# Kernel optimization log

Hardware: AMD Instinct MI355X
Metric: run time of the kernel (lower is better)

## Reference

```python
import jax
import jax.numpy as jnp
from jax import lax


D_MODEL = 1024
BATCH = 32
SEQ = 2048
DEPTH = 4

GRID_W = 64
CTX_LEN = 256
CONV_W = 256
GMLP_W = 256
GMLP_GROUPS = 4
CHUNK = 128
N_Q_HEADS = 8
N_KV_HEADS = 2
HEAD_DIM = 64
Q_PER_KV = N_Q_HEADS // N_KV_HEADS
ATTN_W = N_Q_HEADS * HEAD_DIM
KV_W = N_KV_HEADS * HEAD_DIM
WINDOW = 128
BLOCK = 128
ROPE_BASE = 10000.0
N_BRANCH = 3
D_FF = 2816
N_MOD = 9
EPS = 1e-6
NEG_INF = -1e30

OFF_CB = 0
OFF_CC = OFF_CB + CONV_W
OFF_CH = OFF_CC + CONV_W
OFF_GU = OFF_CH + CONV_W
OFF_GV = OFF_GU + GMLP_W
OFF_Q = OFF_GV + GMLP_W
OFF_K = OFF_Q + ATTN_W
OFF_V = OFF_K + KV_W
OFF_GATE = OFF_V + KV_W
PROJ_W = OFF_GATE + N_BRANCH * D_MODEL


def rmsnorm(x, g):
    xf = x.astype(jnp.float32)
    y = xf * lax.rsqrt(jnp.mean(xf * xf, axis=-1, keepdims=True) + EPS)
    return (y * g.astype(jnp.float32)).astype(x.dtype)


def layernorm(x, g, b):
    xf = x.astype(jnp.float32)
    mu = jnp.mean(xf, axis=-1, keepdims=True)
    var = jnp.mean(jnp.square(xf - mu), axis=-1, keepdims=True)
    y = (xf - mu) * lax.rsqrt(var + EPS)
    return (y * g.astype(jnp.float32) + b.astype(jnp.float32)).astype(x.dtype)


def ada_in(t, g, shift, scale):
    return rmsnorm(t, g) * (1 + scale) + shift


def swiglu(z, w_in, w_out):
    a, u = jnp.split(z @ w_in, 2, axis=-1)
    return (jax.nn.silu(a) * u) @ w_out


def short_conv(z, w):
    zp = jnp.pad(z, ((0, 0), (1, 1), (0, 0)))
    return zp[:, :-2] * w[0] + zp[:, 1:-1] * w[1] + zp[:, 2:] * w[2]


def chunk_mlp(u, v, ln_g, ln_b, ws, bs):
    b, n, _ = u.shape
    u = jax.nn.gelu(u)
    v = layernorm(jax.nn.gelu(v), ln_g, ln_b)
    vc = v.reshape(b, n // CHUNK, CHUNK, GMLP_GROUPS, GMLP_W // GMLP_GROUPS)
    s = jnp.einsum('gpq,bcqgd->bcpgd', ws, vc) + bs.T[None, None, :, :, None]
    return u * s.reshape(b, n, GMLP_W)


def axial_rope(n, dtype):
    rows = n // GRID_W
    r, col = jnp.meshgrid(jnp.arange(rows), jnp.arange(GRID_W), indexing='ij')
    r = r.reshape(-1).astype(jnp.float32)
    col = col.reshape(-1).astype(jnp.float32)
    half = HEAD_DIM // 2
    inv = ROPE_BASE ** (-jnp.arange(0, half, 2, dtype=jnp.float32) / half)
    ang_r = r[:, None] * inv[None, :]
    ang_c = col[:, None] * inv[None, :]
    ang = jnp.concatenate([ang_r, ang_r, ang_c, ang_c], axis=-1)
    return jnp.cos(ang).astype(dtype), jnp.sin(ang).astype(dtype)


def apply_rope(x, cos, sin):
    xs = x.reshape(x.shape[:-1] + (2, 2, HEAD_DIM // 4))
    rot = jnp.stack([-xs[..., 1, :], xs[..., 0, :]], axis=-2).reshape(x.shape)
    return x * cos[None, :, None, :] + rot * sin[None, :, None, :]


def head_q(proj, q_g):
    q = proj[..., OFF_Q:OFF_K].reshape(proj.shape[:2] + (N_Q_HEADS, HEAD_DIM))
    return rmsnorm(q, q_g)


def head_kv(pkv, k_g):
    shp = pkv.shape[:2] + (N_KV_HEADS, HEAD_DIM)
    k = rmsnorm(pkv[..., :KV_W].reshape(shp), k_g)
    v = pkv[..., KV_W:].reshape(shp)
    return k, v


def windowed_attention(q, k, v, kc, vc, sink):
    b, n = q.shape[:2]
    nb = n // BLOCK
    scale = HEAD_DIM ** -0.5
    qb = q.reshape(b, nb, BLOCK, N_KV_HEADS, Q_PER_KV, HEAD_DIM).transpose(1, 0, 2, 3, 4, 5)
    pad = ((0, 0), (BLOCK, BLOCK), (0, 0), (0, 0))
    kp = jnp.pad(k, pad).reshape(b, nb + 2, BLOCK, N_KV_HEADS, HEAD_DIM)
    vp = jnp.pad(v, pad).reshape(b, nb + 2, BLOCK, N_KV_HEADS, HEAD_DIM)

    def band(t):
        return jnp.concatenate([t[:, :-2], t[:, 1:-1], t[:, 2:]], axis=2).transpose(1, 0, 2, 3, 4)

    ks, vs = band(kp), band(vp)
    blk = jnp.arange(nb)[:, None, None]
    qpos = blk * BLOCK + jnp.arange(BLOCK)[None, :, None]
    kpos = blk * BLOCK - BLOCK + jnp.arange(3 * BLOCK)[None, None, :]
    mask = (jnp.abs(kpos - qpos) <= WINDOW) & (kpos >= 0) & (kpos < n)
    sink_l = sink.astype(jnp.float32).reshape(1, N_KV_HEADS, Q_PER_KV, 1, 1)
    n_band = 3 * BLOCK

    def one_block(args):
        qblk, kblk, vblk, m = args
        s_lat = jnp.einsum('bqhgd,bkhd->bhgqk', qblk, kblk).astype(jnp.float32) * scale
        s_lat = jnp.where(m[None, None, None], s_lat, NEG_INF)
        s_ctx = jnp.einsum('bqhgd,bkhd->bhgqk', qblk, kc).astype(jnp.float32) * scale
        s_snk = jnp.broadcast_to(sink_l, s_lat.shape[:-1] + (1,))
        p = jax.nn.softmax(jnp.concatenate([s_lat, s_ctx, s_snk], axis=-1), axis=-1)
        p_lat = p[..., :n_band].astype(vblk.dtype)
        p_ctx = p[..., n_band:-1].astype(vblk.dtype)
        return (jnp.einsum('bhgqk,bkhd->bqhgd', p_lat, vblk)
                + jnp.einsum('bhgqk,bkhd->bqhgd', p_ctx, vc))

    o = lax.map(one_block, (qb, ks, vs, mask))
    return o.transpose(1, 0, 2, 3, 4, 5).reshape(b, n, ATTN_W)


def context_attention(q, k, v, sink):
    b, n = q.shape[:2]
    scale = HEAD_DIM ** -0.5
    qg = q.reshape(b, n, N_KV_HEADS, Q_PER_KV, HEAD_DIM)
    s = jnp.einsum('bqhgd,bkhd->bhgqk', qg, k).astype(jnp.float32) * scale
    s_snk = jnp.broadcast_to(sink.astype(jnp.float32).reshape(1, N_KV_HEADS, Q_PER_KV, 1, 1), s.shape[:-1] + (1,))
    p = jax.nn.softmax(jnp.concatenate([s, s_snk], axis=-1), axis=-1)[..., :-1].astype(v.dtype)
    return jnp.einsum('bhgqk,bkhd->bqhgd', p, v).reshape(b, n, ATTN_W)


def mixer_merge(proj, y_attn, conv_w, ln_g, ln_b, ws, bs, b_gate, w_bc, w_bg, w_ba, w_o):
    y_conv = proj[..., OFF_CB:OFF_CC] * short_conv(proj[..., OFF_CC:OFF_CH] * proj[..., OFF_CH:OFF_GU], conv_w)
    y_gmlp = chunk_mlp(proj[..., OFF_GU:OFF_GV], proj[..., OFF_GV:OFF_Q], ln_g, ln_b, ws, bs)
    gates = jax.nn.sigmoid(proj[..., OFF_GATE:].reshape(proj.shape[:2] + (N_BRANCH, D_MODEL)) + b_gate)
    merged = (gates[..., 0, :] * (y_conv @ w_bc)
              + gates[..., 1, :] * (y_gmlp @ w_bg)
              + gates[..., 2, :] * (y_attn @ w_ba))
    return merged @ w_o


def setup_inputs(seed: int = 0) -> dict:
    key = jax.random.key(seed)
    ks = jax.random.split(key, 24)

    def nrm(k, shape, scale):
        return jax.random.normal(k, shape, jnp.float32) * scale

    L = DEPTH
    return {
        'x': nrm(ks[0], (BATCH, SEQ, D_MODEL), 1.0),
        'c': nrm(ks[1], (BATCH, D_MODEL), 1.0),
        'ctx': nrm(ks[2], (BATCH, CTX_LEN, D_MODEL), 1.0),
        'c_ctx': nrm(ks[3], (D_MODEL,), 1.0),
        'w_mod': nrm(ks[4], (L, D_MODEL, N_MOD * D_MODEL), 0.5 * D_MODEL ** -0.5),
        'b_mod': nrm(ks[5], (L, N_MOD * D_MODEL), 0.02),
        'norm_g': 1.0 + nrm(ks[6], (L, 3, D_MODEL), 0.02),
        'ffn_w_in': nrm(ks[7], (L, 2, D_MODEL, 2 * D_FF), D_MODEL ** -0.5),
        'ffn_w_out': nrm(ks[8], (L, 2, D_FF, D_MODEL), D_FF ** -0.5),
        'w_in': nrm(ks[9], (L, D_MODEL, PROJ_W), D_MODEL ** -0.5),
        'b_gate': nrm(ks[10], (L, N_BRANCH, D_MODEL), 0.02),
        'conv_w': nrm(ks[11], (L, 3, CONV_W), 3 ** -0.5),
        'gmlp_ln_g': 1.0 + nrm(ks[12], (L, GMLP_W), 0.02),
        'gmlp_ln_b': nrm(ks[13], (L, GMLP_W), 0.02),
        'gmlp_ws': nrm(ks[14], (L, GMLP_GROUPS, CHUNK, CHUNK), CHUNK ** -0.5),
        'gmlp_bs': 1.0 + nrm(ks[15], (L, GMLP_GROUPS, CHUNK), 0.02),
        'q_norm_g': 1.0 + nrm(ks[16], (L, HEAD_DIM), 0.02),
        'k_norm_g': 1.0 + nrm(ks[17], (L, HEAD_DIM), 0.02),
        'attn_sink': nrm(ks[18], (L, N_Q_HEADS), 0.5),
        'w_branch_conv': nrm(ks[19], (L, CONV_W, D_MODEL), CONV_W ** -0.5),
        'w_branch_gmlp': nrm(ks[20], (L, GMLP_W, D_MODEL), GMLP_W ** -0.5),
        'w_branch_attn': nrm(ks[21], (L, ATTN_W, D_MODEL), ATTN_W ** -0.5),
        'w_out': nrm(ks[22], (L, D_MODEL, D_MODEL), D_MODEL ** -0.5),
    }


def reference(x, c, ctx, c_ctx, w_mod, b_mod, norm_g, ffn_w_in, ffn_w_out, w_in, b_gate, conv_w,
              gmlp_ln_g, gmlp_ln_b, gmlp_ws, gmlp_bs, q_norm_g, k_norm_g, attn_sink,
              w_branch_conv, w_branch_gmlp, w_branch_attn, w_out):
    bsz, n, _ = x.shape
    cos, sin = axial_rope(n, x.dtype)
    sc = jax.nn.silu(c)
    scc = jax.nn.silu(c_ctx)
    h, hc = x, ctx
    for l in range(DEPTH):
        last = l == DEPTH - 1
        mx = (sc @ w_mod[l] + b_mod[l]).reshape(bsz, 1, N_MOD, D_MODEL)
        mc = (scc @ w_mod[l] + b_mod[l]).reshape(N_MOD, D_MODEL)
        branch = (conv_w[l], gmlp_ln_g[l], gmlp_ln_b[l], gmlp_ws[l], gmlp_bs[l], b_gate[l],
                  w_branch_conv[l], w_branch_gmlp[l], w_branch_attn[l], w_out[l])

        h = h + 0.5 * mx[:, :, 2] * swiglu(ada_in(h, norm_g[l, 0], mx[:, :, 0], mx[:, :, 1]), ffn_w_in[l, 0], ffn_w_out[l, 0])
        hc = hc + 0.5 * mc[2] * swiglu(ada_in(hc, norm_g[l, 0], mc[0], mc[1]), ffn_w_in[l, 0], ffn_w_out[l, 0])

        zx = ada_in(h, norm_g[l, 1], mx[:, :, 3], mx[:, :, 4])
        zc = ada_in(hc, norm_g[l, 1], mc[3], mc[4])
        px = zx @ w_in[l]
        qx = apply_rope(head_q(px, q_norm_g[l]), cos, sin)
        kx, vx = head_kv(px[..., OFF_K:OFF_GATE], k_norm_g[l])
        kx = apply_rope(kx, cos, sin)
        if last:
            kc, vc = head_kv(zc @ w_in[l][:, OFF_K:OFF_GATE], k_norm_g[l])
        else:
            pc = zc @ w_in[l]
            kc, vc = head_kv(pc[..., OFF_K:OFF_GATE], k_norm_g[l])
        ya = windowed_attention(qx, kx, vx, kc, vc, attn_sink[l])
        h = h + mx[:, :, 5] * mixer_merge(px, ya, *branch)
        if not last:
            yc = context_attention(head_q(pc, q_norm_g[l]), kc, vc, attn_sink[l])
            hc = hc + mc[5] * mixer_merge(pc, yc, *branch)

        h = h + 0.5 * mx[:, :, 8] * swiglu(ada_in(h, norm_g[l, 2], mx[:, :, 6], mx[:, :, 7]), ffn_w_in[l, 1], ffn_w_out[l, 1])
        if not last:
            hc = hc + 0.5 * mc[8] * swiglu(ada_in(hc, norm_g[l, 2], mc[6], mc[7]), ffn_w_in[l, 1], ffn_w_out[l, 1])
    return h
```

## Files before the change

kernel.hip:

```cpp
#include <hip/hip_runtime.h>
#include <hip/hip_cooperative_groups.h>
#include <cstdio>
namespace cg = cooperative_groups;

#ifndef MK_SINGLE
#define MK_SINGLE 1
#endif

#define LAS __attribute__((address_space(3)))
typedef unsigned short bf16_t;
typedef short bf16x8 __attribute__((ext_vector_type(8)));
typedef short bf16x4 __attribute__((ext_vector_type(4)));
typedef float f32x4 __attribute__((ext_vector_type(4)));
typedef unsigned u32x4 __attribute__((ext_vector_type(4)));
typedef unsigned u32x2 __attribute__((ext_vector_type(2)));
typedef float f32x2 __attribute__((ext_vector_type(2)));

constexpr int D = 1024, NB = 32, SEQ = 2048, NL = 4, CTXL = 256, DFF = 2816, PROJ = 5120, NMOD = 9;
constexpr int T_LAT = NB * SEQ, T_CTX = NB * CTXL, T_ALL = T_LAT + T_CTX;
constexpr int NB0 = 14, NB1 = NB - NB0;
constexpr int U1 = NB0 * (SEQ + CTXL);
constexpr int TH_MAX = NB1 * (SEQ + CTXL);
__host__ __device__ __forceinline__ constexpr int part_nb(int s) { return s ? NB1 : NB0; }
__host__ __device__ __forceinline__ constexpr int part_lat(int s) { return part_nb(s) * SEQ; }
__host__ __device__ __forceinline__ constexpr int part_rows(int s) { return part_nb(s) * (SEQ + CTXL); }
__host__ __device__ __forceinline__ constexpr int part_u0(int s) { return s ? U1 : 0; }
constexpr int OFF_CB = 0, OFF_CC = 256, OFF_CH = 512, OFF_GU = 768, OFF_GV = 1024, OFF_Q = 1280, OFF_K = 1792, OFF_V = 1920, OFF_GATE = 2048;
constexpr float EPS = 1e-6f;
constexpr float LOG2E = 1.4426950408889634f;

enum { I_X = 0, I_C, I_CTX, I_CCTX, I_WMOD, I_BMOD, I_NORMG, I_FFNIN, I_FFNOUT, I_WIN, I_BGATE, I_CONVW, I_LNG, I_LNB, I_GWS, I_GBS, I_QG, I_KG, I_SINK, I_WBC, I_WBG, I_WBA, I_WOUT, N_IN };

constexpr size_t W_FIN0 = 0, W_FIN1 = 5767168, W_FOUT0 = 11534336, W_FOUT1 = 14417920, W_WIN = 17301504, W_WB = 22544384, W_WO = 23592960, W_GWS = 24641536, W_LAYER = 24707072;
constexpr size_t WS_WT = 0;
constexpr size_t WS_MOD = WS_WT + NL * W_LAYER * 2;
constexpr size_t WS_ROPE = WS_MOD + (size_t)NL * 33 * 9216 * 4;
constexpr size_t WS_HC = WS_ROPE + 8192;
constexpr size_t WS_A = WS_HC + (size_t)T_CTX * D * 4;
constexpr size_t WS_R1 = WS_A + (size_t)T_ALL * D * 2;
constexpr size_t WS_VTL = WS_R1 + (size_t)TH_MAX * PROJ * 2;
constexpr size_t WS_VTC = WS_VTL + (size_t)NB1 * 2 * 64 * 2048 * 2;
constexpr size_t WS_BAR = WS_VTC + (size_t)NB1 * 2 * 64 * 256 * 2;
constexpr size_t WS_H = WS_BAR + 16384;
constexpr size_t WS_END = WS_H + (size_t)T_ALL * D * 2;

constexpr int LDS_BYTES = 143360;
constexpr int N_PHASES = 1 + 17 * NL;

struct Params {
    const float* in[N_IN];
    float* out;
    unsigned char* ws;
    int ph_lo, ph_hi;
};

__device__ __forceinline__ unsigned cvt_pk_bf16(float lo, float hi) { unsigned r; asm volatile("v_cvt_pk_bf16_f32 %0, %1, %2" : "=v"(r) : "v"(lo), "v"(hi)); return r; }
__device__ __forceinline__ int tid_opaque() { int t = threadIdx.x; asm volatile("" : "+v"(t)); return t; }
__device__ __forceinline__ int bid_opaque() { int b = blockIdx.x; asm volatile("" : "+s"(b)); return b; }
__device__ __forceinline__ float bf_lo(unsigned w) { return __uint_as_float(w << 16); }
__device__ __forceinline__ float bf_hi(unsigned w) { return __uint_as_float(w & 0xffff0000u); }
__device__ __forceinline__ float fast_rcp(float x) { return __builtin_amdgcn_rcpf(x); }
__device__ __forceinline__ float fast_exp2(float x) { return __builtin_amdgcn_exp2f(x); }
__device__ __forceinline__ float sigmoidf_(float x) { return fast_rcp(1.0f + fast_exp2(-x * LOG2E)); }
__device__ __forceinline__ float siluf_(float x) { return x * sigmoidf_(x); }
__device__ __forceinline__ float gelu_tanh(float x) { const float z = 0.7978845608028654f * (x + 0.044715f * x * x * x); return x * sigmoidf_(2.0f * z); }
__device__ __forceinline__ float shx(float v, int m, int lane) { return __int_as_float(__builtin_amdgcn_ds_bpermute((lane ^ m) << 2, __float_as_int(v))); }
__device__ __forceinline__ float wave_sum(float v, int lane) {
    v += shx(v, 1, lane); v += shx(v, 2, lane); v += shx(v, 4, lane); v += shx(v, 8, lane); v += shx(v, 16, lane); v += shx(v, 32, lane); return v;
}
__device__ __forceinline__ void unpack8(const u32x4 w, float (&f)[8]) {
    f[0] = bf_lo(w.x); f[1] = bf_hi(w.x); f[2] = bf_lo(w.y); f[3] = bf_hi(w.y); f[4] = bf_lo(w.z); f[5] = bf_hi(w.z); f[6] = bf_lo(w.w); f[7] = bf_hi(w.w);
}
__device__ __forceinline__ u32x4 pack8(const float (&f)[8]) {
    u32x4 w; w.x = cvt_pk_bf16(f[0], f[1]); w.y = cvt_pk_bf16(f[2], f[3]); w.z = cvt_pk_bf16(f[4], f[5]); w.w = cvt_pk_bf16(f[6], f[7]); return w;
}

struct RowMap { size_t row0; int is_ctx; int modrow; };
__device__ __forceinline__ RowMap map_row(int u) {
    const int s = (u >= U1) ? 1 : 0, v = u - s * U1, latN = part_lat(s); RowMap r;
    if (v < latN) { r.row0 = (size_t)(s ? NB0 * SEQ : 0) + v; r.is_ctx = 0; r.modrow = (int)(r.row0 >> 11); }
    else { r.row0 = (size_t)(s ? NB0 * CTXL : 0) + (v - latN); r.is_ctx = 1; r.modrow = 32; }
    return r;
}

namespace pg8 {
constexpr int BM = 256, BK = 64, HALF = 128, HTB = HALF * BK * 2, STAGE_BYTES = 8 * HTB, NXCD = 8, WGM = 4;
__device__ __forceinline__ int lds_byte(int r, int c) { const int st = (r >> 4) * 2 + (c >> 5), rr = r & 15, cc = c & 31, ob = rr * 64 + cc * 2; return st * 1024 + (ob ^ (((ob >> 9) & 1) << 5)); }
__device__ __forceinline__ void stage_rc(int b, int& R, int& C) { const int st = b / 1024, sb = b % 1024, swz = sb ^ (((sb >> 9) & 1) << 5); R = (st >> 1) * 16 + swz / 64; C = (st & 1) * 32 + (swz % 64) / 2; }
__device__ __forceinline__ int perm32(int rho) { const int n = rho >> 4, i = rho & 15; return 8 * (i >> 2) + 4 * n + (i & 3); }

struct Unit { int pm, pn; };
struct Gemm { const bf16_t* A; int lda; const bf16_t* Bt; int ldb; int M, N, K; int skip_ctx; };

struct StaticOrder {
    int nM, nN, nwg, G, c, skip;
    __device__ void init(int M, int N, int G_, int c_, int skip_) { nM = M / BM; nN = N / BM; nwg = nM * nN; G = G_; c = c_; skip = skip_; }
    __device__ bool next(int i, Unit& u) const {
        const long L = (long)i * G + c; if (L >= nwg) return false;
        int wgid = (int)L; { const int q = nwg / NXCD, r = nwg % NXCD, xcd = wgid % NXCD, off = wgid / NXCD; wgid = (xcd < r ? xcd * (q + 1) : r * (q + 1) + (xcd - r) * q) + off; }
        const int nig = WGM * nN, gid = wgid / nig, fm = gid * WGM, gsz = (nM - fm) < WGM ? (nM - fm) : WGM;
        u.pm = fm + ((wgid % nig) % gsz); u.pn = (wgid % nig) / gsz; if (skip && u.pm >= NB0 * 8) u.pm += NB0; return true;
    }
};

template <class Epi>
__device__ __forceinline__ void gemm_phase(LAS unsigned char* lds, const Gemm g, const Epi& E) {
    const int tid = tid_opaque(), wid = __builtin_amdgcn_readfirstlane(tid >> 6), lane = tid & 63, wr = wid >> 2, wc = wid & 3, fr = lane & 15, fq = lane >> 4;
    const int K = g.K, nt = K / BK;
    StaticOrder S; S.init(g.M, g.N, (int)gridDim.x, bid_opaque(), g.skip_ctx);
    unsigned voffA[2], voffB[2];
#pragma unroll
    for (int i = 0; i < 2; ++i) { int R, C; stage_rc(tid * 16 + i * 8192, R, C); const int Rb = Epi::PERM ? ((R & ~31) + perm32(R & 31)) : R;
        voffA[i] = (unsigned)(R * g.lda + C) * 2u; voffB[i] = (unsigned)(Rb * g.ldb + C) * 2u; }
    const size_t kstep = (size_t)(BK * 2);
    const size_t hstepA = (size_t)HALF * g.lda * 2, hstepB = (size_t)HALF * g.ldb * 2;
    const size_t tstepA = 2 * hstepA, tstepB = 2 * hstepB;
    const unsigned ldsw = (unsigned)wid * 1024u;
    const int aoff = lds_byte(wr * 64 + fr, fq * 8), boff = lds_byte(wc * 32 + fr, fq * 8);
#define PG8_SA(b, h) (((b) * 2 + (h)) * HTB)
#define PG8_SB(b, h) ((4 + (b) * 2 + (h)) * HTB)
#define PG8_STAGE(bufoff, gbase, voff) do { _Pragma("unroll") for (int _i = 0; _i < 2; ++_i) \
        __builtin_amdgcn_global_load_lds((const unsigned*)((const char*)(gbase) + (voff)[_i]), (LAS unsigned*)(lds + (bufoff) + ldsw + _i * 8192), 16, 0, 0); } while (0)
#define PG8_LDA(dst, b, h) do { _Pragma("unroll") for (int m = 0; m < 4; ++m) _Pragma("unroll") for (int k = 0; k < 2; ++k) dst[m][k] = *(const LAS bf16x8*)(lds + PG8_SA(b, h) + aoff + m * 2048 + k * 1024); } while (0)
#define PG8_LDB(dst, b, h) do { _Pragma("unroll") for (int n = 0; n < 2; ++n) _Pragma("unroll") for (int k = 0; k < 2; ++k) dst[n][k] = *(const LAS bf16x8*)(lds + PG8_SB(b, h) + boff + n * 2048 + k * 1024); } while (0)
#define PG8_MMA(ai, bj, At, Bt) do { __builtin_amdgcn_s_setprio(1); _Pragma("unroll") for (int m = 0; m < 4; ++m) _Pragma("unroll") for (int n = 0; n < 2; ++n) _Pragma("unroll") for (int k = 0; k < 2; ++k) \
        acc[ai][bj][m][n] = __builtin_amdgcn_mfma_f32_16x16x32_bf16(Bt[n][k], At[m][k], acc[ai][bj][m][n], 0, 0, 0); __builtin_amdgcn_s_setprio(0); } while (0)
#define PG8_WAIT_V(n) asm volatile("s_waitcnt vmcnt(" #n ")" ::: "memory")
#define PG8_WAIT_L(n) asm volatile("s_waitcnt lgkmcnt(" #n ")" ::: "memory")
#define PG8_BAR __builtin_amdgcn_s_barrier()
#define PG8_SCHED __builtin_amdgcn_sched_barrier(0)
#define PG8_KLOOP(TB, TE) for (int t = (TB); t < (TE); t += 2) { \
// ... 98 lines not shown
                        h[n * 4 + j] = h2[0]; h[n * 4 + j + 1] = h2[1]; }
                *(u32x4*)(O + (size_t)(row0 + ai * HALF + m * 16) * DFF + col0) = pack8(h);
            }
    }
};
struct EpiBf16 {
    static constexpr bool PERM = true, MIDK = false;
    bf16_t* O; int ldc; const float* bias; int bias_col0;
    __device__ __forceinline__ void operator()(const f32x4 (&acc)[2][2][4][2], const Unit& u, int wr, int wc, int fr, int fq) const {
        const int row0 = u.pm * BM + wr * 64 + fr, col0 = u.pn * BM + wc * 32 + 8 * fq;
        const bool hb = (u.pn * BM >= bias_col0);
        f32x4 bv[2][2];
#pragma unroll
        for (int bj = 0; bj < 2; ++bj)
#pragma unroll
            for (int n = 0; n < 2; ++n) bv[bj][n] = hb ? *(const f32x4*)(bias + (col0 - bias_col0) + bj * HALF + 4 * n) : (f32x4){0.f, 0.f, 0.f, 0.f};
#pragma unroll
        for (int ai = 0; ai < 2; ++ai)
#pragma unroll
            for (int m = 0; m < 4; ++m) { bf16_t* rowp = O + (size_t)(row0 + ai * HALF + m * 16) * ldc + col0;
#pragma unroll
                for (int bj = 0; bj < 2; ++bj) { f32x4 v0 = acc[ai][bj][m][0] + bv[bj][0], v1 = acc[ai][bj][m][1] + bv[bj][1];
                    if (hb) {
#pragma unroll
                        for (int j = 0; j < 4; j += 2) {
                            const f32x2 c0 = (f32x2){fminf(fmaxf(v0[j], -30.f), 30.f), fminf(fmaxf(v0[j + 1], -30.f), 30.f)} * (-LOG2E);
                            const f32x2 c1 = (f32x2){fminf(fmaxf(v1[j], -30.f), 30.f), fminf(fmaxf(v1[j + 1], -30.f), 30.f)} * (-LOG2E);
                            const f32x2 e0 = (f32x2){fast_exp2(c0[0]), fast_exp2(c0[1])} + 1.0f, e1 = (f32x2){fast_exp2(c1[0]), fast_exp2(c1[1])} + 1.0f;
                            v0[j] = e0[0]; v0[j + 1] = e0[1]; v1[j] = e1[0]; v1[j + 1] = e1[1]; } }
                    u32x4 w; w.x = cvt_pk_bf16(v0[0], v0[1]); w.y = cvt_pk_bf16(v0[2], v0[3]); w.z = cvt_pk_bf16(v1[0], v1[1]); w.w = cvt_pk_bf16(v1[2], v1[3]);
                    *(u32x4*)(rowp + bj * HALF) = w; } }
    }
};
struct EpiResid {
    static constexpr bool PERM = true, MIDK = false;
    const float* x_lat; const float* x_ctx; bf16_t* hbuf; float* out; const float* mod; int gate_idx; float gscale; int tile0; int mode;
    template <int MODE> __device__ __forceinline__ void body(const f32x4 (&acc)[2][2][4][2], const Unit& u, int wr, int wc, int fr, int fq) const {
        const int urow0 = (tile0 + u.pm) * BM;
        const RowMap rm = map_row(urow0);
        const float* gp = mod + (size_t)rm.modrow * (NMOD * D) + gate_idx * D;
        const int rloc = wr * 64 + fr, col0 = u.pn * BM + wc * 32 + 8 * fq;
        const float* xs = (rm.is_ctx ? x_ctx : x_lat) + rm.row0 * D + col0;
        bf16_t* hb = hbuf + (size_t)urow0 * D + col0;
        float* ob = out + rm.row0 * D + col0;
        const bool st_ok = (MODE != 2) || !rm.is_ctx;
        constexpr int MG = (MODE == 0) ? 2 : 4;
#pragma unroll
        for (int bj = 0; bj < 2; ++bj) {
            const f32x4 g0 = *(const f32x4*)(gp + col0 + bj * HALF) * gscale, g1 = *(const f32x4*)(gp + col0 + bj * HALF + 4) * gscale;
#pragma unroll
            for (int ai = 0; ai < 2; ++ai)
#pragma unroll
                for (int mg = 0; mg < 4; mg += MG) {
                    f32x4 xf[MODE == 0 ? MG : 1][2]; u32x4 xw[MODE == 0 ? 1 : MG];
#pragma unroll
                    for (int mm = 0; mm < MG; ++mm) { const size_t ro = (size_t)(rloc + ai * HALF + (mg + mm) * 16) * D + bj * HALF;
                        if constexpr (MODE == 0) { xf[mm][0] = *(const f32x4*)(xs + ro); xf[mm][1] = *(const f32x4*)(xs + ro + 4); }
                        else xw[mm] = *(const u32x4*)(hb + ro); }
                    __builtin_amdgcn_sched_barrier(0);
#pragma unroll
                    for (int mm = 0; mm < MG; ++mm) { const int m = mg + mm; const size_t ro = (size_t)(rloc + ai * HALF + m * 16) * D + bj * HALF;
                        f32x4 x0, x1;
                        if constexpr (MODE == 0) { x0 = xf[mm][0]; x1 = xf[mm][1]; }
                        else { const u32x4 w = xw[mm]; x0 = (f32x4){bf_lo(w.x), bf_hi(w.x), bf_lo(w.y), bf_hi(w.y)}; x1 = (f32x4){bf_lo(w.z), bf_hi(w.z), bf_lo(w.w), bf_hi(w.w)}; }
                        const f32x4 y0 = x0 + g0 * acc[ai][bj][m][0], y1 = x1 + g1 * acc[ai][bj][m][1];
                        if constexpr (MODE == 2) { if (st_ok) { *(f32x4*)(ob + ro) = y0; *(f32x4*)(ob + ro + 4) = y1; } }
                        else { u32x4 w; w.x = cvt_pk_bf16(y0[0], y0[1]); w.y = cvt_pk_bf16(y0[2], y0[3]); w.z = cvt_pk_bf16(y1[0], y1[1]); w.w = cvt_pk_bf16(y1[2], y1[3]); *(u32x4*)(hb + ro) = w; }
                    }
                    __builtin_amdgcn_sched_barrier(0);
                }
        }
    }
    __device__ __forceinline__ void operator()(const f32x4 (&acc)[2][2][4][2], const Unit& u, int wr, int wc, int fr, int fq) const {
        if (mode == 1) body<1>(acc, u, wr, wc, fr, fq);
        else if (mode == 0) body<0>(acc, u, wr, wc, fr, fq);
        else body<2>(acc, u, wr, wc, fr, fq);
    }
};
struct EpiBranch {
    static constexpr bool PERM = true, MIDK = true;
    bf16_t* P;
    __device__ __forceinline__ u32x4 ld_raw(unsigned off) const { return *(const u32x4*)((const char*)P + (size_t)off * 2u); }
    __device__ __forceinline__ void to_e(const u32x4 w, float (&e)[8]) const { unpack8(w, e); }
    template <int WHICH> __device__ __forceinline__ void mid(f32x4 (&acc)[2][2][4][2], const Unit& u, int wr, int wc, int fr, int fq) const {
        unsigned base = (unsigned)(u.pm * BM + wr * 64 + fr) * PROJ + (unsigned)(u.pn * BM + wc * 32 + 8 * fq) + OFF_GATE + WHICH * D;
        asm volatile("" : "+v"(base));
#pragma unroll
        for (int ai = 0; ai < 2; ++ai)
#pragma unroll
            for (int mp = 0; mp < 2; ++mp) {
                u32x4 wa[2][2], wb[2][2];
#pragma unroll
                for (int mm = 0; mm < 2; ++mm)
#pragma unroll
                    for (int bj = 0; bj < 2; ++bj) { const unsigned o = base + (unsigned)(ai * HALF + (mp * 2 + mm) * 16) * PROJ + bj * HALF; wa[mm][bj] = ld_raw(o); wb[mm][bj] = ld_raw(o + D); }
                __builtin_amdgcn_sched_barrier(0);
#pragma unroll
                for (int mm = 0; mm < 2; ++mm)
#pragma unroll
                    for (int bj = 0; bj < 2; ++bj) { float ea[8], eb[8]; to_e(wa[mm][bj], ea); to_e(wb[mm][bj], eb);
#pragma unroll
                        for (int n = 0; n < 2; ++n)
#pragma unroll
                            for (int j = 0; j < 4; j += 2) { const f32x2 r2 = (f32x2){fast_rcp(ea[n * 4 + j]), fast_rcp(ea[n * 4 + j + 1])}, b2 = (f32x2){eb[n * 4 + j], eb[n * 4 + j + 1]};
                                const f32x2 v2 = (f32x2){acc[ai][bj][mp * 2 + mm][n][j], acc[ai][bj][mp * 2 + mm][n][j + 1]} * (b2 * r2);
                                acc[ai][bj][mp * 2 + mm][n][j] = v2[0]; acc[ai][bj][mp * 2 + mm][n][j + 1] = v2[1]; } }
                __builtin_amdgcn_sched_barrier(0);
            }
    }
// ... 98 lines not shown
            f32x4 a[5];
#pragma unroll
            for (int i = 0; i < 5; ++i) a[i] = (f32x4){0.f, 0.f, 0.f, 0.f};
            for (int k = 0; k < D; k += 16) {
                f32x4 w[16];
#pragma unroll
                for (int kk = 0; kk < 16; ++kk) w[kk] = *(const f32x4*)(wp + (size_t)(k + kk) * (NMOD * D));
#pragma unroll
                for (int i = 0; i < 5; ++i) { const int r = (i < 4) ? wid + 8 * i : 32;
#pragma unroll
                    for (int k4 = 0; k4 < 4; ++k4) { const f32x4 s4 = *(const LAS f32x4*)(sc + r * D + k + 4 * k4);
                        a[i] += s4[0] * w[4 * k4] + s4[1] * w[4 * k4 + 1] + s4[2] * w[4 * k4 + 2] + s4[3] * w[4 * k4 + 3]; } }
            }
            const f32x4 bv = *(const f32x4*)(p.in[I_BMOD] + (size_t)l * (NMOD * D) + n0);
#pragma unroll
            for (int i = 0; i < 5; ++i) { const int r = (i < 4) ? wid + 8 * i : 32; if (i < 4 || wid == 0) *(f32x4*)(MOD + ((size_t)l * 33 + r) * (NMOD * D) + n0) = a[i] + bv; }
        }
        __syncthreads();
    }
}

__device__ void phase_norm(const Params& p, int l, int j, bool from_inputs, bool skip_ctx) {
    const int tid = tid_opaque(), wid = tid >> 6, lane = tid & 63;
    bf16_t* A = (bf16_t*)(p.ws + WS_A);
    const bf16_t* hbuf = (const bf16_t*)(p.ws + WS_H);
    const float* MOD = (const float*)(p.ws + WS_MOD) + (size_t)l * 33 * (NMOD * D);
    const float* ng = p.in[I_NORMG] + ((size_t)l * 3 + j) * D;
    constexpr int NR = 4;
    for (int u = (bid_opaque() * 8 + wid) * NR; u < T_ALL; u += gridDim.x * 8 * NR) {
        const RowMap rm = map_row(u);
        if (skip_ctx && rm.is_ctx) continue;
        const float* sh = MOD + (size_t)rm.modrow * (NMOD * D) + (3 * j) * D; const float* sc = sh + D;
        f32x4 v[NR][4]; float ss[NR];
        if (from_inputs) { const float* x = (rm.is_ctx ? p.in[I_CTX] : p.in[I_X]) + rm.row0 * D;
#pragma unroll
            for (int rr = 0; rr < NR; ++rr)
#pragma unroll
                for (int i = 0; i < 4; ++i) v[rr][i] = *(const f32x4*)(x + rr * D + i * 256 + lane * 4);
        } else { const bf16_t* x = hbuf + (size_t)u * D;
#pragma unroll
            for (int rr = 0; rr < NR; ++rr)
#pragma unroll
                for (int i = 0; i < 4; ++i) { const u32x2 w = *(const u32x2*)(x + rr * D + i * 256 + lane * 4); v[rr][i] = (f32x4){bf_lo(w.x), bf_hi(w.x), bf_lo(w.y), bf_hi(w.y)}; }
        }
        f32x4 gm[4], s0[4];
#pragma unroll
        for (int i = 0; i < 4; ++i) { const int k = i * 256 + lane * 4; gm[i] = *(const f32x4*)(ng + k) * (*(const f32x4*)(sc + k) + 1.0f); s0[i] = *(const f32x4*)(sh + k); }
#pragma unroll
        for (int rr = 0; rr < NR; ++rr) { ss[rr] = 0.f;
#pragma unroll
            for (int i = 0; i < 4; ++i) ss[rr] += v[rr][i][0] * v[rr][i][0] + v[rr][i][1] * v[rr][i][1] + v[rr][i][2] * v[rr][i][2] + v[rr][i][3] * v[rr][i][3]; }
#pragma unroll
        for (int st = 1; st < 64; st <<= 1)
#pragma unroll
            for (int rr = 0; rr < NR; ++rr) ss[rr] += shx(ss[rr], st, lane);
#pragma unroll
        for (int rr = 0; rr < NR; ++rr) { const float rstd = rsqrtf(ss[rr] * (1.0f / D) + EPS);
#pragma unroll
            for (int i = 0; i < 4; ++i) { const int k = i * 256 + lane * 4;
                const f32x4 y = v[rr][i] * rstd * gm[i] + s0[i];
                u32x2 w; w.x = cvt_pk_bf16(y[0], y[1]); w.y = cvt_pk_bf16(y[2], y[3]);
                *(u32x2*)(A + (size_t)(u + rr) * D + k) = w; } }
    }
}

__device__ void phase_prep(const Params& p, int l, int hs, LAS unsigned char* lds) {
    const int THp = part_rows(hs), latN = part_lat(hs);
    const int tid = tid_opaque(), wid = tid >> 6, lane = tid & 63;
    bf16_t* P = (bf16_t*)(p.ws + WS_R1);
    bf16_t* VTL = (bf16_t*)(p.ws + WS_VTL); bf16_t* VTC = (bf16_t*)(p.ws + WS_VTC);
    const float* qg = p.in[I_QG] + l * 64; const float* kg = p.in[I_KG] + l * 64;
// ... 295 lines not shown
            __builtin_amdgcn_fence(__ATOMIC_RELEASE, "agent");
            asm volatile("s_waitcnt vmcnt(0)" ::: "memory");
            const unsigned og = xb_add(&bar[XB_TOP], 1u);
            const unsigned tg = og / nx;
            if (og + 1u == (tg + 1u) * nx) xb_add(&bar[XB_TOPGEN], 1u);
            else XB_SPIN(xb_ld(&bar[XB_TOPGEN]) == tg, bar);
            __builtin_amdgcn_fence(__ATOMIC_ACQUIRE, "agent");
            xb_add(&bar[XB_XGEN(x)], 1u);
            asm volatile("s_waitcnt vmcnt(0)" ::: "memory");
        } else {
            XB_SPIN(xb_ld(&bar[XB_XGEN(x)]) == gen, bar);
            __builtin_amdgcn_fence(__ATOMIC_ACQUIRE, "agent");
            asm volatile("s_waitcnt vmcnt(0)" ::: "memory");
        }
    }
    __syncthreads();
}

__device__ void run_phase(const Params& p, int ph, LAS unsigned char* lds) {
    if (ph == 0) {
#ifndef SKIP_SETUP
 phase_setup(p, lds);
#endif
 return; }
    const int q = ph - 1, l = q / 17, r = q % 17;
    const bf16_t* W = (const bf16_t*)(p.ws + WS_WT) + (size_t)l * W_LAYER;
    const float* MOD = (const float*)(p.ws + WS_MOD) + (size_t)l * 33 * (NMOD * D);
    bf16_t* HB = (bf16_t*)(p.ws + WS_H);
    const bool first = (l == 0 && r <= 2);
    const bool lastl = (l == NL - 1);
    bf16_t* A = (bf16_t*)(p.ws + WS_A); bf16_t* R1 = (bf16_t*)(p.ws + WS_R1);
    if (r == 0 || r == 3 || r == 14) {
#ifndef SKIP_NORM
 phase_norm(p, l, r == 0 ? 0 : (r == 3 ? 1 : 2), first, lastl && r == 14);
#endif
 return; }
    if (r == 1 || r == 15) {
        const int j = (r == 1) ? 0 : 1;
        const int sk = (lastl && j == 1) ? 1 : 0;
        pg8::Gemm g{A, D, W + (j ? W_FIN1 : W_FIN0), D, sk ? T_LAT : T_ALL, 2 * DFF, D, sk};
        pg8::EpiSwiglu E{R1};
#ifndef SKIP_UP
        pg8::gemm_phase(lds, g, E);
#endif
        return;
    }
    if (r == 2 || r == 16) {
        const int j = (r == 2) ? 0 : 1;
        const int sk = (lastl && j == 1) ? 1 : 0;
        pg8::Gemm g{R1, DFF, W + (j ? W_FOUT1 : W_FOUT0), DFF, sk ? T_LAT : T_ALL, D, DFF, sk};
        pg8::EpiResid E{p.in[I_X], p.in[I_CTX], HB, p.out, MOD, j ? 8 : 2, 0.5f, 0, first ? 0 : ((l == NL - 1 && r == 16) ? 2 : 1)};
#ifndef SKIP_DOWN
        pg8::gemm_phase(lds, g, E);
#endif
        return;
    }
    const int hs = (r - 4) / 5, rr = (r - 4) % 5;
    if (rr == 0) { pg8::Gemm g{A + (size_t)part_u0(hs) * D, D, W + W_WIN, D, part_rows(hs), PROJ, D, 0}; pg8::EpiBf16 E{R1, PROJ, p.in[I_BGATE] + (size_t)l * 3 * D, OFF_GATE};
#ifndef SKIP_PROJ
 pg8::gemm_phase(lds, g, E);
#endif
 return; }
    if (rr == 1) {
#ifndef SKIP_PREP
 phase_prep(p, l, hs, lds);
#endif
 return; }
    if (rr == 2) {
#ifndef SKIP_MIX
 phase_mixers(p, l, hs, lds, lastl);
#endif
 return; }
    if (rr == 3) { pg8::Gemm g{A + (size_t)part_u0(hs) * D, D, W + W_WB, D, lastl ? part_lat(hs) : part_rows(hs), D, D, 0}; pg8::EpiBranch E{R1};
#ifndef SKIP_BRANCH
 pg8::gemm_phase(lds, g, E);
#endif
 return; }
    { pg8::Gemm g{R1, PROJ, W + W_WO, D, lastl ? part_lat(hs) : part_rows(hs), D, D, 0}; pg8::EpiResid E{p.in[I_X], p.in[I_CTX], HB, p.out, MOD, 5, 1.0f, part_u0(hs) / 256, 1};
#ifndef SKIP_OUT
 pg8::gemm_phase(lds, g, E);
#endif
 }
}

__global__ __launch_bounds__(512, 2) void fwd_megakernel(Params p) {
    extern __shared__ __attribute__((aligned(16))) unsigned char shm[];
    LAS unsigned char* lds = (LAS unsigned char*)shm;
#if MK_SINGLE
    volatile LAS unsigned* bst = (volatile LAS unsigned*)(lds + LDS_BYTES - 16);
    if (threadIdx.x == 0) { bst[0] = 0u; bst[1] = 0u; }
    __syncthreads();
    xcd_barrier_post((unsigned*)(p.ws + WS_BAR));
#endif
    for (int ph = p.ph_lo; ph < p.ph_hi; ++ph) {
#if defined(__HIP_DEVICE_COMPILE__)
        const __attribute__((address_space(4))) char* kp = (const __attribute__((address_space(4))) char*)__builtin_amdgcn_kernarg_segment_ptr();
        asm volatile("" : "+s"(kp));
        const Params lp = *(const Params*)(const char*)kp;
#else
        const Params lp = p;
#endif
        run_phase(lp, ph, lds);
#if MK_SINGLE
        if (ph + 1 < lp.ph_hi) {
            if (ph == 0) cg::this_grid().sync();
            else xcd_barrier((unsigned*)(lp.ws + WS_BAR), (volatile LAS unsigned*)(lds + LDS_BYTES - 16));
        }
#endif
    }
}

extern "C" void kernel_launch(void* const* d_in, const int* in_sizes, int n_in, void* d_out, int out_size, void* d_ws, size_t ws_size, hipStream_t stream) {
    static int grid = 0;
    if (grid == 0) {
        if (n_in != N_IN || out_size != T_LAT * D || ws_size < WS_END) { fprintf(stderr, "kernel_launch: unexpected shapes (n_in %d out %d ws %zu need %zu)\n", n_in, out_size, ws_size, (size_t)WS_END); grid = -1; return; }
        int dev = 0, cus = 0, per_cu = 0;
        (void)hipGetDevice(&dev); (void)hipDeviceGetAttribute(&cus, hipDeviceAttributeMultiprocessorCount, dev);
        if (hipFuncSetAttribute((const void*)fwd_megakernel, hipFuncAttributeMaxDynamicSharedMemorySize, LDS_BYTES) != hipSuccess) { fprintf(stderr, "kernel_launch: hipFuncSetAttribute failed\n"); grid = -1; return; }
        if (hipOccupancyMaxActiveBlocksPerMultiprocessor(&per_cu, (const void*)fwd_megakernel, 512, LDS_BYTES) != hipSuccess || per_cu < 1) { fprintf(stderr, "kernel_launch: occupancy query gave %d\n", per_cu); per_cu = 1; }
        (void)hipGetLastError();
        grid = cus * per_cu;
    }
    if (grid < 0) return;
    Params p{};
    for (int i = 0; i < N_IN; ++i) p.in[i] = (const float*)d_in[i];
    p.out = (float*)d_out; p.ws = (unsigned char*)d_ws;
#if MK_SINGLE
    p.ph_lo = 0; p.ph_hi = N_PHASES;
    if (hipMemsetAsync((char*)d_ws + WS_BAR, 0, 16384, stream) != hipSuccess) { fprintf(stderr, "kernel_launch: memset of the barrier words failed\n"); return; }
    void* args[] = {&p};
    hipError_t e = hipLaunchCooperativeKernel((const void*)fwd_megakernel, dim3(grid), dim3(512), args, LDS_BYTES, stream);
    if (e != hipSuccess) fprintf(stderr, "cooperative launch failed: %s (grid %d)\n", hipGetErrorString(e), grid);
#else
    for (int ph = 0; ph < N_PHASES; ++ph) {
        p.ph_lo = ph; p.ph_hi = ph + 1;
        hipLaunchKernelGGL(fwd_megakernel, dim3(grid), dim3(512), LDS_BYTES, stream, p);
    }
#endif
}
```

Before: 16.81 ms.

## Fuse residual-add and next adaLN rmsnorm into down/out GEMM epilogues

The residual GEMM epilogues (FFN down projections and mixer output) now compute per-row sum-of-squares partials and combine them across the four column tiles through global slots and per-tile counters with spin-waiting. They then apply the next rmsnorm plus adaLN scale/shift and write the normalized bf16 activations directly. This removes the separate norm phases and their grid barriers, except the very first norm, which now also writes the bf16 residual copy. The scheduler is changed for N=4 GEMMs so all column tiles of a row block are co-scheduled in the same chunk, and the counter wait has a timeout fallback. Tiles wait on each other inside the epilogue, which risks stalls or deadlock if co-scheduling assumptions fail, and there is extra workspace traffic.

```diff
diff --git a/kernel.hip b/kernel.hip
--- a/kernel.hip
+++ b/kernel.hip
@@ -41,7 +41,9 @@
 constexpr size_t WS_VTL = WS_R1 + (size_t)TH_MAX * PROJ * 2;
 constexpr size_t WS_VTC = WS_VTL + (size_t)NB1 * 2 * 64 * 2048 * 2;
 constexpr size_t WS_BAR = WS_VTC + (size_t)NB1 * 2 * 64 * 256 * 2;
-constexpr size_t WS_H = WS_BAR + 16384;
+constexpr size_t WS_CNT = WS_BAR + 16384;
+constexpr size_t WS_XS = WS_CNT + 32768;
+constexpr size_t WS_H = WS_XS + (size_t)288 * 256 * 4 * 4;
 constexpr size_t WS_END = WS_H + (size_t)T_ALL * D * 2;
 
 constexpr int LDS_BYTES = 143360;
@@ -96,7 +98,15 @@
     int nM, nN, nwg, G, c, skip;
     __device__ void init(int M, int N, int G_, int c_, int skip_) { nM = M / BM; nN = N / BM; nwg = nM * nN; G = G_; c = c_; skip = skip_; }
     __device__ bool next(int i, Unit& u) const {
-        const long L = (long)i * G + c; if (L >= nwg) return false;
+        const long L = (long)i * G + c; if (L >= nwg + 32) return false;
+        if (nN == 4) {
+            const int ch = (int)(L >> 5), p5 = (int)(L & 31), xcd = p5 & 7, qf = nM >> 3, rem = nM & 7;
+            if (ch > qf || (ch == qf && xcd >= rem)) return false;
+            u.pm = (xcd < rem ? xcd * (qf + 1) : rem * (qf + 1) + (xcd - rem) * qf) + ch; u.pn = p5 >> 3;
+            if (skip && u.pm >= NB0 * 8) u.pm += NB0;
+            return true;
+        }
+        if (L >= nwg) return false;
         int wgid = (int)L; { const int q = nwg / NXCD, r = nwg % NXCD, xcd = wgid % NXCD, off = wgid / NXCD; wgid = (xcd < r ? xcd * (q + 1) : r * (q + 1) + (xcd - r) * q) + off; }
         const int nig = WGM * nN, gid = wgid / nig, fm = gid * WGM, gsz = (nM - fm) < WGM ? (nM - fm) : WGM;
         u.pm = fm + ((wgid % nig) % gsz); u.pn = (wgid % nig) / gsz; if (skip && u.pm >= NB0 * 8) u.pm += NB0; return true;
@@ -261,19 +271,22 @@
                     *(u32x4*)(rowp + bj * HALF) = w; } }
     }
 };
-struct EpiResid {
+template <int MODE_, bool FUSE_> struct EpiResid {
     static constexpr bool PERM = true, MIDK = false;
     const float* x_lat; const float* x_ctx; bf16_t* hbuf; float* out; const float* mod; int gate_idx; float gscale; int tile0; int mode;
-    template <int MODE> __device__ __forceinline__ void body(const f32x4 (&acc)[2][2][4][2], const Unit& u, int wr, int wc, int fr, int fq) const {
+    int nj; const float* ng; const float* nmod; bf16_t* Aout; float* xs; unsigned* cnt; LAS unsigned char* lds;
+    template <int MODE> __device__ __forceinline__ void body(f32x4 (&acc)[2][2][4][2], const Unit& u, int, int, int, int) const {
+        const int t_ = tid_opaque(); const int wr = t_ >> 8, wc = (t_ >> 6) & 3, fr = t_ & 15, fq = (t_ >> 4) & 3;
         const int urow0 = (tile0 + u.pm) * BM;
         const RowMap rm = map_row(urow0);
         const float* gp = mod + (size_t)rm.modrow * (NMOD * D) + gate_idx * D;
-        const int rloc = wr * 64 + fr, col0 = u.pn * BM + wc * 32 + 8 * fq;
-        const float* xs = (rm.is_ctx ? x_ctx : x_lat) + rm.row0 * D + col0;
-        bf16_t* hb = hbuf + (size_t)urow0 * D + col0;
-        float* ob = out + rm.row0 * D + col0;
+        int rloc = wr * 64 + fr, col0 = u.pn * BM + wc * 32 + 8 * fq;
+        asm volatile("" : "+v"(rloc), "+v"(col0));
+        const unsigned loff = (unsigned)rloc * D + (unsigned)col0;
+        const char* hbase = (const char*)(hbuf + (size_t)urow0 * D);
+        const char* obase = (const char*)(out + rm.row0 * D);
         const bool st_ok = (MODE != 2) || !rm.is_ctx;
-        constexpr int MG = (MODE == 0) ? 2 : 4;
+        constexpr int MG = 4;
 #pragma unroll
         for (int bj = 0; bj < 2; ++bj) {
             const f32x4 g0 = *(const f32x4*)(gp + col0 + bj * HALF) * gscale, g1 = *(const f32x4*)(gp + col0 + bj * HALF + 4) * gscale;
@@ -281,29 +294,79 @@
             for (int ai = 0; ai < 2; ++ai)
 #pragma unroll
                 for (int mg = 0; mg < 4; mg += MG) {
-                    f32x4 xf[MODE == 0 ? MG : 1][2]; u32x4 xw[MODE == 0 ? 1 : MG];
-#pragma unroll
-                    for (int mm = 0; mm < MG; ++mm) { const size_t ro = (size_t)(rloc + ai * HALF + (mg + mm) * 16) * D + bj * HALF;
-                        if constexpr (MODE == 0) { xf[mm][0] = *(const f32x4*)(xs + ro); xf[mm][1] = *(const f32x4*)(xs + ro + 4); }
-                        else xw[mm] = *(const u32x4*)(hb + ro); }
+                    u32x4 xw[MG];
+#pragma unroll
+                    for (int mm = 0; mm < MG; ++mm) xw[mm] = *(const u32x4*)(hbase + (size_t)(loff + (unsigned)((ai * HALF + (mg + mm) * 16) * D + bj * HALF)) * 2u);
                     __builtin_amdgcn_sched_barrier(0);
 #pragma unroll
-                    for (int mm = 0; mm < MG; ++mm) { const int m = mg + mm; const size_t ro = (size_t)(rloc + ai * HALF + m * 16) * D + bj * HALF;
-                        f32x4 x0, x1;
-                        if constexpr (MODE == 0) { x0 = xf[mm][0]; x1 = xf[mm][1]; }
-                        else { const u32x4 w = xw[mm]; x0 = (f32x4){bf_lo(w.x), bf_hi(w.x), bf_lo(w.y), bf_hi(w.y)}; x1 = (f32x4){bf_lo(w.z), bf_hi(w.z), bf_lo(w.w), bf_hi(w.w)}; }
+                    for (int mm = 0; mm < MG; ++mm) { const int m = mg + mm; const unsigned eo = loff + (unsigned)((ai * HALF + m * 16) * D + bj * HALF);
+                        const u32x4 w = xw[mm];
+                        const f32x4 x0 = (f32x4){bf_lo(w.x), bf_hi(w.x), bf_lo(w.y), bf_hi(w.y)}, x1 = (f32x4){bf_lo(w.z), bf_hi(w.z), bf_lo(w.w), bf_hi(w.w)};
                         const f32x4 y0 = x0 + g0 * acc[ai][bj][m][0], y1 = x1 + g1 * acc[ai][bj][m][1];
-                        if constexpr (MODE == 2) { if (st_ok) { *(f32x4*)(ob + ro) = y0; *(f32x4*)(ob + ro + 4) = y1; } }
-                        else { u32x4 w; w.x = cvt_pk_bf16(y0[0], y0[1]); w.y = cvt_pk_bf16(y0[2], y0[3]); w.z = cvt_pk_bf16(y1[0], y1[1]); w.w = cvt_pk_bf16(y1[2], y1[3]); *(u32x4*)(hb + ro) = w; }
+                        if constexpr (MODE == 2) { if (st_ok) { *(f32x4*)(obase + (size_t)eo * 4u) = y0; *(f32x4*)(obase + (size_t)eo * 4u + 16) = y1; } }
+                        else { if constexpr (!FUSE_) { u32x4 o; o.x = cvt_pk_bf16(y0[0], y0[1]); o.y = cvt_pk_bf16(y0[2], y0[3]); o.z = cvt_pk_bf16(y1[0], y1[1]); o.w = cvt_pk_bf16(y1[2], y1[3]); *(u32x4*)((char*)hbase + (size_t)eo * 2u) = o; }
+                               acc[ai][bj][m][0] = y0; acc[ai][bj][m][1] = y1; }
                     }
                     __builtin_amdgcn_sched_barrier(0);
                 }
         }
-    }
-    __device__ __forceinline__ void operator()(const f32x4 (&acc)[2][2][4][2], const Unit& u, int wr, int wc, int fr, int fq) const {
-        if (mode == 1) body<1>(acc, u, wr, wc, fr, fq);
-        else if (mode == 0) body<0>(acc, u, wr, wc, fr, fq);
-        else body<2>(acc, u, wr, wc, fr, fq);
+        if constexpr (MODE != 2) {
+            if (!FUSE_) return;
+            const int lane = fq * 16 + fr, T = tile0 + u.pm;
+            LAS float* Pt = (LAS float*)(lds + STAGE_BYTES);
+            LAS float* St = Pt + 1024;
+#pragma unroll
+            for (int ai = 0; ai < 2; ++ai)
+#pragma unroll
+                for (int m = 0; m < 4; ++m) { float sq = 0.f;
+#pragma unroll
+                    for (int bj = 0; bj < 2; ++bj)
+#pragma unroll
+                        for (int n = 0; n < 2; ++n) { const f32x4 v = acc[ai][bj][m][n]; sq += (v[0] * v[0] + v[1] * v[1]) + (v[2] * v[2] + v[3] * v[3]); }
+                    sq += shx(sq, 16, lane); sq += shx(sq, 32, lane);
+                    if (fq == 0) Pt[(ai * HALF + rloc + m * 16) * 4 + wc] = sq; }
+            asm volatile("s_waitcnt lgkmcnt(0)" ::: "memory"); __builtin_amdgcn_s_barrier(); asm volatile("" ::: "memory");
+            const int idx = wc * 32 + (lane & 31), row = (idx >> 6) * HALF + wr * 64 + (idx & 63);
+            float* slot = xs + ((size_t)T * BM + row) * 4;
+            if (lane < 32) { const f32x4 p4 = *(const LAS f32x4*)(Pt + row * 4);
+                __hip_atomic_store(slot + u.pn, (p4[0] + p4[1]) + (p4[2] + p4[3]), __ATOMIC_RELAXED, __HIP_MEMORY_SCOPE_AGENT); }
+            asm volatile("s_waitcnt vmcnt(0)" ::: "memory");
+            unsigned* cw = cnt + T * 2 + wr;
+            if (lane == 0) __hip_atomic_fetch_add(cw, 1u, __ATOMIC_RELAXED, __HIP_MEMORY_SCOPE_AGENT);
+            unsigned loff2 = loff; asm volatile("" : "+v"(loff2));
+#pragma unroll
+            for (int bj = 0; bj < 2; ++bj)
+#pragma unroll
+                for (int ai = 0; ai < 2; ++ai)
+#pragma unroll
+                    for (int m = 0; m < 4; ++m) { const f32x4 y0 = acc[ai][bj][m][0], y1 = acc[ai][bj][m][1];
+                        u32x4 o; o.x = cvt_pk_bf16(y0[0], y0[1]); o.y = cvt_pk_bf16(y0[2], y0[3]); o.z = cvt_pk_bf16(y1[0], y1[1]); o.w = cvt_pk_bf16(y1[2], y1[3]);
+                        *(u32x4*)((char*)hbase + (size_t)(loff2 + (unsigned)((ai * HALF + m * 16) * D + bj * HALF)) * 2u) = o; }
+            if (wc == 0) { unsigned spins = 0;
+                while ((unsigned)__builtin_amdgcn_readfirstlane(__hip_atomic_load(cw, __ATOMIC_RELAXED, __HIP_MEMORY_SCOPE_AGENT)) < 16u) { __builtin_amdgcn_s_sleep(1); if (++spins > (1u << 19)) break; } }
+            asm volatile("s_waitcnt vmcnt(0) lgkmcnt(0)" ::: "memory"); __builtin_amdgcn_s_barrier(); asm volatile("" ::: "memory");
+            if (lane < 32) { float q = 0.f;
+#pragma unroll
+                for (int t = 0; t < 4; ++t) q += __hip_atomic_load(slot + t, __ATOMIC_RELAXED, __HIP_MEMORY_SCOPE_AGENT);
+                St[row] = rsqrtf(q * (1.0f / D) + EPS); }
+            asm volatile("s_waitcnt vmcnt(0) lgkmcnt(0)" ::: "memory"); __builtin_amdgcn_s_barrier(); asm volatile("" ::: "memory");
+            const float* sh = nmod + (size_t)rm.modrow * (NMOD * D) + (3 * nj) * D; const float* scp = sh + D;
+            char* abase = (char*)(Aout + (size_t)urow0 * D); unsigned loff3 = loff; asm volatile("" : "+v"(loff3));
+#pragma unroll
+            for (int bj = 0; bj < 2; ++bj) { const int cc = col0 + bj * HALF;
+                const f32x4 gm0 = *(const f32x4*)(ng + cc) * (*(const f32x4*)(scp + cc) + 1.0f), gm1 = *(const f32x4*)(ng + cc + 4) * (*(const f32x4*)(scp + cc + 4) + 1.0f);
+                const f32x4 s0 = *(const f32x4*)(sh + cc), s1 = *(const f32x4*)(sh + cc + 4);
+#pragma unroll
+                for (int ai = 0; ai < 2; ++ai)
+#pragma unroll
+                    for (int m = 0; m < 4; ++m) { const float rstd = St[ai * HALF + rloc + m * 16];
+                        const f32x4 y0 = acc[ai][bj][m][0] * rstd * gm0 + s0, y1 = acc[ai][bj][m][1] * rstd * gm1 + s1;
+                        u32x4 w; w.x = cvt_pk_bf16(y0[0], y0[1]); w.y = cvt_pk_bf16(y0[2], y0[3]); w.z = cvt_pk_bf16(y1[0], y1[1]); w.w = cvt_pk_bf16(y1[2], y1[3]);
+                        *(u32x4*)(abase + (size_t)(loff3 + (unsigned)((ai * HALF + m * 16) * D + bj * HALF)) * 2u) = w; } }
+        }
+    }
+    __device__ __forceinline__ void operator()(f32x4 (&acc)[2][2][4][2], const Unit& u, int wr, int wc, int fr, int fq) const {
+        body<MODE_>(acc, u, wr, wc, fr, fq);
     }
 };
 struct EpiBranch {
@@ -468,11 +531,12 @@
         if (skip_ctx && rm.is_ctx) continue;
         const float* sh = MOD + (size_t)rm.modrow * (NMOD * D) + (3 * j) * D; const float* sc = sh + D;
         f32x4 v[NR][4]; float ss[NR];
-        if (from_inputs) { const float* x = (rm.is_ctx ? p.in[I_CTX] : p.in[I_X]) + rm.row0 * D;
+        if (from_inputs) { const float* x = (rm.is_ctx ? p.in[I_CTX] : p.in[I_X]) + rm.row0 * D; bf16_t* hw = (bf16_t*)(p.ws + WS_H) + (size_t)u * D;
 #pragma unroll
             for (int rr = 0; rr < NR; ++rr)
 #pragma unroll
-                for (int i = 0; i < 4; ++i) v[rr][i] = *(const f32x4*)(x + rr * D + i * 256 + lane * 4);
+                for (int i = 0; i < 4; ++i) { v[rr][i] = *(const f32x4*)(x + rr * D + i * 256 + lane * 4);
+                    u32x2 w; w.x = cvt_pk_bf16(v[rr][i][0], v[rr][i][1]); w.y = cvt_pk_bf16(v[rr][i][2], v[rr][i][3]); *(u32x2*)(hw + rr * D + i * 256 + lane * 4) = w; }
         } else { const bf16_t* x = hbuf + (size_t)u * D;
 #pragma unroll
             for (int rr = 0; rr < NR; ++rr)
@@ -834,7 +898,7 @@
     bf16_t* A = (bf16_t*)(p.ws + WS_A); bf16_t* R1 = (bf16_t*)(p.ws + WS_R1);
     if (r == 0 || r == 3 || r == 14) {
 #ifndef SKIP_NORM
- phase_norm(p, l, r == 0 ? 0 : (r == 3 ? 1 : 2), first, lastl && r == 14);
+ if (l == 0 && r == 0) phase_norm(p, l, 0, true, false);
 #endif
  return; }
     if (r == 1 || r == 15) {
@@ -851,9 +915,13 @@
         const int j = (r == 2) ? 0 : 1;
         const int sk = (lastl && j == 1) ? 1 : 0;
         pg8::Gemm g{R1, DFF, W + (j ? W_FOUT1 : W_FOUT0), DFF, sk ? T_LAT : T_ALL, D, DFF, sk};
-        pg8::EpiResid E{p.in[I_X], p.in[I_CTX], HB, p.out, MOD, j ? 8 : 2, 0.5f, 0, first ? 0 : ((l == NL - 1 && r == 16) ? 2 : 1)};
+        const int nj = (r == 2) ? 1 : (lastl ? -1 : 0), ln = (r == 2) ? l : l + 1;
+        const bool fin = (lastl && r == 16);
+        const float* ngp = p.in[I_NORMG] + ((size_t)(nj < 0 ? 0 : ln) * 3 + (nj < 0 ? 0 : nj)) * D; const float* nmp = (const float*)(p.ws + WS_MOD) + (size_t)(nj < 0 ? 0 : ln) * 33 * (NMOD * D);
+        unsigned* cntp = (unsigned*)(p.ws + WS_CNT) + (size_t)(l * 3 + (r == 2 ? 0 : 2)) * 576;
 #ifndef SKIP_DOWN
-        pg8::gemm_phase(lds, g, E);
+        if (fin) { pg8::EpiResid<2, false> E{p.in[I_X], p.in[I_CTX], HB, p.out, MOD, 8, 0.5f, 0, 2, -1, ngp, nmp, A, (float*)(p.ws + WS_XS), cntp, lds}; pg8::gemm_phase(lds, g, E); }
+        else { pg8::EpiResid<1, true> E{p.in[I_X], p.in[I_CTX], HB, p.out, MOD, j ? 8 : 2, 0.5f, 0, 1, nj, ngp, nmp, A, (float*)(p.ws + WS_XS), cntp, lds}; pg8::gemm_phase(lds, g, E); }
 #endif
         return;
     }
@@ -878,7 +946,8 @@
  pg8::gemm_phase(lds, g, E);
 #endif
  return; }
-    { pg8::Gemm g{R1, PROJ, W + W_WO, D, lastl ? part_lat(hs) : part_rows(hs), D, D, 0}; pg8::EpiResid E{p.in[I_X], p.in[I_CTX], HB, p.out, MOD, 5, 1.0f, part_u0(hs) / 256, 1};
+    { pg8::Gemm g{R1, PROJ, W + W_WO, D, lastl ? part_lat(hs) : part_rows(hs), D, D, 0}; pg8::EpiResid<1, true> E{p.in[I_X], p.in[I_CTX], HB, p.out, MOD, 5, 1.0f, part_u0(hs) / 256, 1,
+                        2, p.in[I_NORMG] + ((size_t)l * 3 + 2) * D, MOD, A, (float*)(p.ws + WS_XS), (unsigned*)(p.ws + WS_CNT) + (size_t)(l * 3 + 1) * 576, lds};
 #ifndef SKIP_OUT
  pg8::gemm_phase(lds, g, E);
 #endif
@@ -904,7 +973,8 @@
 #endif
         run_phase(lp, ph, lds);
 #if MK_SINGLE
-        if (ph + 1 < lp.ph_hi) {
+        const int r_ = (ph - 1) % 17;
+        if (ph + 1 < lp.ph_hi && !(ph > 1 && (r_ == 0 || r_ == 3 || r_ == 14))) {
             if (ph == 0) cg::this_grid().sync();
             else xcd_barrier((unsigned*)(lp.ws + WS_BAR), (volatile LAS unsigned*)(lds + LDS_BYTES - 16));
         }
@@ -929,7 +999,7 @@
     p.out = (float*)d_out; p.ws = (unsigned char*)d_ws;
 #if MK_SINGLE
     p.ph_lo = 0; p.ph_hi = N_PHASES;
-    if (hipMemsetAsync((char*)d_ws + WS_BAR, 0, 16384, stream) != hipSuccess) { fprintf(stderr, "kernel_launch: memset of the barrier words failed\n"); return; }
+    if (hipMemsetAsync((char*)d_ws + WS_BAR, 0, 16384 + 32768, stream) != hipSuccess) { fprintf(stderr, "kernel_launch: memset of the barrier words failed\n"); return; }
     void* args[] = {&p};
     hipError_t e = hipLaunchCooperativeKernel((const void*)fwd_megakernel, dim3(grid), dim3(512), args, LDS_BYTES, stream);
     if (e != hipSuccess) fprintf(stderr, "cooperative launch failed: %s (grid %d)\n", hipGetErrorString(e), grid);
```

Measured after the change: 16.61 ms, median of 2. No clear change (-1.2%).
